# Optimization experiments

Hardware: AMD Instinct MI355X
Metric: run time of the kernel (lower is better)

The kernel has to match this reference:

```python
"""Hybrid bidirectional encoder trunk (Hymba-style parallel head groups).

Each layer: RMSNorm -> one combined input projection whose columns are split
between two head groups that read the same normalised input:
  group A: 2-D neighbourhood attention over the (ROWS x GRID_W) token grid,
           min(8, ROWS) x 16 clamped window, keys/values gathered per query row,
           learned per-head relative-position bias over the 2-D offset;
  group B: sliding-window grouped-query attention (|t - s| <= 128) with ALiBi
           distance penalty and a learned per-head sink logit, banded blocks;
-> per-group RMSNorm -> concat -> one output projection -> residual add.
Then RMSNorm -> gated MLP with a centred width-3 depthwise convolution between
the up-projection and the SiLU gate -> residual add. Final RMSNorm.

Inputs:  x_prompt (BATCH, SEQ, D_MODEL), x_sample (DEC_BATCH, DEC_SEQ, D_MODEL)
Outputs: y_prompt (BATCH, SEQ, D_MODEL), y_sample (DEC_BATCH, DEC_SEQ, D_MODEL)
"""
import math
import jax, jax.numpy as jnp
from jax import lax
import numpy as np

D_MODEL = 1024
BATCH = 1
SEQ = 16384
DEPTH = 2
DEC_BATCH = 2
DEC_SEQ = 16384

HEAD_DIM = 64
H_A = 8
D_A = H_A * HEAD_DIM
H_B = 8
H_KV = 2
GROUP = H_B // H_KV
D_B = H_B * HEAD_DIM
D_KV = H_KV * HEAD_DIM
D_MIX = D_A + D_B
W_IN_COLS = 3 * D_A + D_B + 2 * D_KV
GRID_W = 64
KH_MAX = 8
KW = 16
WINDOW = 128
BLOCK = 128
D_FF = 2816
CONV_W = 3
EPS = 1e-6


def rmsnorm(x, g):
    xf = x.astype(jnp.float32)
    inv = lax.rsqrt(jnp.mean(xf * xf, axis=-1, keepdims=True) + EPS)
    return (xf * inv).astype(x.dtype) * g


def neighbourhood_attention(q, k, v, rpb):
    B, T = q.shape[0], q.shape[1]
    rows = T // GRID_W
    kh = min(KH_MAX, rows)
    scale = 1.0 / math.sqrt(HEAD_DIM)
    q = q.reshape(B, rows, GRID_W, H_A, HEAD_DIM)
    k = k.reshape(B, rows, GRID_W, H_A, HEAD_DIM)
    v = v.reshape(B, rows, GRID_W, H_A, HEAD_DIM)
    cols = np.arange(GRID_W)
    col_start = np.clip(cols - KW // 2, 0, GRID_W - KW)
    col_idx = col_start[:, None] + np.arange(KW)
    dc = jnp.asarray(col_idx - cols[:, None] + (KW - 1))

    def row_step(r):
        rs = jnp.clip(r - kh // 2, 0, rows - kh)
        q_r = lax.dynamic_index_in_dim(q, r, axis=1, keepdims=False)
        k_w = lax.dynamic_slice_in_dim(k, rs, kh, axis=1)[:, :, col_idx]
        v_w = lax.dynamic_slice_in_dim(v, rs, kh, axis=1)[:, :, col_idx]
        dr = rs + jnp.arange(kh) - r + (KH_MAX - 1)
        bias = rpb[:, dr[:, None, None], dc[None]]
        bias = bias.transpose(0, 2, 1, 3).astype(jnp.float32)
        s = jnp.einsum('bqhd,brqwhd->bhqrw', q_r, k_w).astype(jnp.float32) * scale + bias[None]
        p = jax.nn.softmax(s.reshape(B, H_A, GRID_W, kh * KW), axis=-1)
        p = p.reshape(B, H_A, GRID_W, kh, KW).astype(v.dtype)
        return jnp.einsum('bhqrw,brqwhd->bqhd', p, v_w)

    out = lax.map(row_step, jnp.arange(rows))
    return out.transpose(1, 0, 2, 3, 4).reshape(B, T, D_A)


def sliding_window_attention(q, k, v, sinks):
    B, T = q.shape[0], q.shape[1]
    nb = T // BLOCK
    scale = 1.0 / math.sqrt(HEAD_DIM)
    slopes = jnp.exp2(-8.0 * jnp.arange(1, H_B + 1, dtype=jnp.float32) / H_B)
    slope = slopes.reshape(H_KV, GROUP)[None, :, :, None, None]
    sink = sinks.astype(jnp.float32).reshape(H_KV, GROUP)[None, :, :, None]
    q = q.reshape(B, nb, BLOCK, H_KV, GROUP, HEAD_DIM)
    pad = ((0, 0), (BLOCK, BLOCK), (0, 0), (0, 0))
    kp = jnp.pad(k, pad)
    vp = jnp.pad(v, pad)

    def block_step(i):
        q_i = lax.dynamic_index_in_dim(q, i, axis=1, keepdims=False)
        k_i = lax.dynamic_slice_in_dim(kp, i * BLOCK, 3 * BLOCK, axis=1)
        v_i = lax.dynamic_slice_in_dim(vp, i * BLOCK, 3 * BLOCK, axis=1)
        t = i * BLOCK + jnp.arange(BLOCK)
        s_pos = (i - 1) * BLOCK + jnp.arange(3 * BLOCK)
        dist = jnp.abs(t[:, None] - s_pos[None, :])
        valid = (dist <= WINDOW) & (s_pos >= 0)[None, :] & (s_pos < T)[None, :]
        logits = jnp.einsum('bqkgd,bskd->bkgqs', q_i, k_i).astype(jnp.float32) * scale
        logits = logits - slope * dist.astype(jnp.float32)
        logits = jnp.where(valid, logits, -jnp.inf)
        m = jnp.maximum(jnp.max(logits, axis=-1), sink)
        e = jnp.exp(logits - m[..., None])
        denom = jnp.sum(e, axis=-1) + jnp.exp(sink - m)
        p = (e / denom[..., None]).astype(v.dtype)
        return jnp.einsum('bkgqs,bskd->bqkgd', p, v_i).reshape(B, BLOCK, D_B)

    out = lax.map(block_step, jnp.arange(nb))
    return out.transpose(1, 0, 2, 3).reshape(B, T, D_B)


def dwconv3(u, w, b):
    up = jnp.pad(u, ((0, 0), (1, 1), (0, 0)))
    return up[:, :-2] * w[0] + up[:, 1:-1] * w[1] + up[:, 2:] * w[2] + b


def trunk(x, norm_mix, w_in, rpb, sinks, norm_grp, w_out, norm_ffn, w_up, conv_w, conv_b, w_down, norm_final):
    B, T = x.shape[0], x.shape[1]
    for l in range(DEPTH):
        h = rmsnorm(x, norm_mix[l])
        proj = h @ w_in[l]
        o = 0
        qa = proj[..., o:o + D_A].reshape(B, T, H_A, HEAD_DIM); o += D_A
        ka = proj[..., o:o + D_A].reshape(B, T, H_A, HEAD_DIM); o += D_A
        va = proj[..., o:o + D_A].reshape(B, T, H_A, HEAD_DIM); o += D_A
        qb = proj[..., o:o + D_B].reshape(B, T, H_B, HEAD_DIM); o += D_B
        kb = proj[..., o:o + D_KV].reshape(B, T, H_KV, HEAD_DIM); o += D_KV
        vb = proj[..., o:o + D_KV].reshape(B, T, H_KV, HEAD_DIM)
        out_a = neighbourhood_attention(qa, ka, va, rpb[l])
        out_b = sliding_window_attention(qb, kb, vb, sinks[l])
        out_a = rmsnorm(out_a, norm_grp[l, :D_A])
        out_b = rmsnorm(out_b, norm_grp[l, D_A:])
        x = x + jnp.concatenate([out_a, out_b], axis=-1) @ w_out[l]
        h = rmsnorm(x, norm_ffn[l])
        u = dwconv3(h @ w_up[l], conv_w[l], conv_b[l])
        gate, val = u[..., :D_FF], u[..., D_FF:]
        x = x + (jax.nn.silu(gate) * val) @ w_down[l]
    return rmsnorm(x, norm_final)


def setup_inputs(seed: int = 0) -> dict:
    key = jax.random.key(seed)
    ks = jax.random.split(key, 16)
    f32 = jnp.float32
    nrm = lambda k, shape, s: jax.random.normal(k, shape, f32) * s
    return {
        "x_prompt": nrm(ks[0], (BATCH, SEQ, D_MODEL), 1.0),
        "x_sample": nrm(ks[1], (DEC_BATCH, DEC_SEQ, D_MODEL), 1.0),
        "norm_mix": 1.0 + nrm(ks[2], (DEPTH, D_MODEL), 0.02),
        "w_in": nrm(ks[3], (DEPTH, D_MODEL, W_IN_COLS), D_MODEL ** -0.5),
        "rpb": nrm(ks[4], (DEPTH, H_A, 2 * KH_MAX - 1, 2 * KW - 1), 0.5),
        "sinks": nrm(ks[5], (DEPTH, H_B), 0.5),
        "norm_grp": 1.0 + nrm(ks[6], (DEPTH, D_MIX), 0.02),
        "w_out": nrm(ks[7], (DEPTH, D_MIX, D_MODEL), D_MIX ** -0.5),
        "norm_ffn": 1.0 + nrm(ks[8], (DEPTH, D_MODEL), 0.02),
        "w_up": nrm(ks[9], (DEPTH, D_MODEL, 2 * D_FF), D_MODEL ** -0.5),
        "conv_w": nrm(ks[10], (DEPTH, CONV_W, 2 * D_FF), CONV_W ** -0.5),
        "conv_b": nrm(ks[11], (DEPTH, 2 * D_FF), 0.02),
        "w_down": nrm(ks[12], (DEPTH, D_FF, D_MODEL), D_FF ** -0.5),
        "norm_final": 1.0 + nrm(ks[13], (D_MODEL,), 0.02),
    }


def reference(x_prompt, x_sample, norm_mix, w_in, rpb, sinks, norm_grp, w_out, norm_ffn, w_up, conv_w, conv_b, w_down, norm_final):
    y_prompt = trunk(x_prompt, norm_mix, w_in, rpb, sinks, norm_grp, w_out, norm_ffn, w_up, conv_w, conv_b, w_down, norm_final)
    y_sample = trunk(x_sample, norm_mix, w_in, rpb, sinks, norm_grp, w_out, norm_ffn, w_up, conv_w, conv_b, w_down, norm_final)
    return (y_prompt, y_sample)
```

## Files before the change

### kernel.hip

```cpp
#include <hip/hip_runtime.h>
#include <cstdio>
#include <cstdint>

#ifndef MK_N_LAUNCHES
#define MK_N_LAUNCHES 1
#endif

#ifndef REP_MASK
#define REP_MASK 0
#endif
#define LAS __attribute__((address_space(3)))
#define GAS __attribute__((address_space(1)))
typedef unsigned short bf16_t;
typedef short bf16x8 __attribute__((ext_vector_type(8)));
typedef short s16x4 __attribute__((ext_vector_type(4)));
typedef float f32x2 __attribute__((ext_vector_type(2)));
typedef float f32x4 __attribute__((ext_vector_type(4)));
typedef float f32x16 __attribute__((ext_vector_type(16)));
typedef unsigned u32x2 __attribute__((ext_vector_type(2)));
typedef unsigned u32x4 __attribute__((ext_vector_type(4)));
typedef __bf16 bf16x2_t __attribute__((ext_vector_type(2)));

constexpr int SEQ = 16384, NSEQ = 3, M = NSEQ * SEQ;
constexpr int D = 1024, NIN = 2304, DFF = 2816, NUP = 2 * DFF, DEPTH = 2;
constexpr int COL_QA = 0, COL_KA = 512, COL_VA = 1024, COL_QB = 1536, COL_KB = 2048, COL_VB = 2176;
constexpr float EPS = 1e-6f;
constexpr float LOG2E = 1.4426950408889634f;
constexpr float C2 = 0.125f * LOG2E;
#ifndef UP_WGM
#define UP_WGM 8
#endif
constexpr int UPM = 252;
constexpr int MP = M + NSEQ - 1;
constexpr int UP_NM = (MP + UPM - 1) / UPM;

constexpr size_t MiB = 1u << 20;
constexpr size_t WS_CTL = 0, CTL_ZERO_BYTES = 64 * 1024;
constexpr size_t W_IN_B = (size_t)NIN * D * 2, W_OUT_B = (size_t)D * D * 2, W_UP_B = (size_t)NUP * D * 2, W_DN_B = (size_t)D * DFF * 2;
constexpr size_t WS_W = 1 * MiB, W_LAYER_B = W_IN_B + W_OUT_B + W_UP_B + W_DN_B;
constexpr size_t WS_XB = 48 * MiB + 4096;
constexpr size_t WS_SSX = 146 * MiB, WS_SSA = 149 * MiB;
constexpr size_t WS_PROJ = 152 * MiB;
constexpr size_t WS_ATT = 368 * MiB;
constexpr size_t WS_HID = 152 * MiB;
constexpr size_t WS_END = 464 * MiB;
static_assert(WS_W + DEPTH * W_LAYER_B <= 48 * MiB && WS_XB + (size_t)(MP + 300) * D * 2 <= WS_SSX && WS_SSX + (size_t)M * 64 <= WS_SSA && WS_SSA + (size_t)M * 64 <= WS_PROJ, "ws map");
static_assert(WS_PROJ + (size_t)M * NIN * 2 <= WS_ATT && WS_ATT + (size_t)M * D * 2 <= WS_END && WS_HID + (size_t)M * DFF * 2 <= WS_END, "ws map");
constexpr int CW_BAR = 1024;

constexpr int RING_BYTES = 131072;
constexpr int MISC_OFF = RING_BYTES;
constexpr int TAB_OFF = RING_BYTES + 1024;
constexpr int TAB_BYTES = 26 * 1024;
constexpr int LDS_BYTES = TAB_OFF + TAB_BYTES;
constexpr int NWAVES = 8;

__device__ __forceinline__ unsigned cvtpk(float lo, float hi) { f32x2 v = {lo, hi}; bf16x2_t b = __builtin_convertvector(v, bf16x2_t); return __builtin_bit_cast(unsigned, b); }
__device__ __forceinline__ float wave_sum(float v) {
#pragma unroll
    for (int o = 1; o < 64; o <<= 1) v += __shfl_xor(v, o);
    return v;
}
__device__ __forceinline__ float dpp_shr1(float x) { return __int_as_float(__builtin_amdgcn_update_dpp(0, __float_as_int(x), 0x111, 0xf, 0xf, true)); }
__device__ __forceinline__ float dpp_shl1(float x) { return __int_as_float(__builtin_amdgcn_update_dpp(0, __float_as_int(x), 0x101, 0xf, 0xf, true)); }
__device__ __forceinline__ float swap_max(float v) { auto rr = __builtin_amdgcn_permlane32_swap(__float_as_uint(v), __float_as_uint(v), false, false); return fmaxf(__uint_as_float(rr[0]), __uint_as_float(rr[1])); }
__device__ __forceinline__ float swap_sum(float v) { auto rr = __builtin_amdgcn_permlane32_swap(__float_as_uint(v), __float_as_uint(v), false, false); return __uint_as_float(rr[0]) + __uint_as_float(rr[1]); }
#define LDS_WAIT() asm volatile("s_waitcnt lgkmcnt(0)" ::: "memory")
__device__ __forceinline__ void glds16(const void* gsrc, unsigned lds_dst) { unsigned keep;
    asm volatile("s_mov_b32 %0, m0\n\ts_mov_b32 m0, %2\n\ts_nop 0\n\tglobal_load_lds_dwordx4 %1, off\n\ts_mov_b32 m0, %0" : "=&s"(keep) : "v"(gsrc), "s"(lds_dst) : "memory"); }
#define VM_WAIT() asm volatile("s_waitcnt vmcnt(0)" ::: "memory")

namespace pg8 {
constexpr int BM = 256, BK = 64, HALF = 128, HTB = HALF * BK * 2, NXCD = 8, WGM = 8;
__host__ __device__ __forceinline__ int lds_byte(int r, int c) { const int st = (r >> 4) * 2 + (c >> 5), rr = r & 15, cc = c & 31, ob = rr * 64 + cc * 2; return st * 1024 + (ob ^ (((ob >> 9) & 1) << 5)); }
__host__ __device__ __forceinline__ void stage_rc(int b, int& R, int& C) { const int st = b / 1024, sb = b % 1024, swz = sb ^ (((sb >> 9) & 1) << 5); R = (st >> 1) * 16 + swz / 64; C = (st & 1) * 32 + (swz % 64) / 2; }
__host__ __device__ __forceinline__ int perm32(int rho) { const int n = rho >> 4, i = rho & 15; return 8 * (i >> 2) + 4 * n + (i & 3); }

struct Unit { int pm, pn; };
struct Gemm { const char* A; const char* Bt; int K; long a_tstep, a_hstep, b_tstep, b_hstep; int amap; long a_pad; };

struct StaticOrder {
    int nM, nN, nwg, G, c, wgm;
    __device__ void init(int nM_, int nN_, int G_, int c_, int wgm_ = WGM) { nM = nM_; nN = nN_; nwg = nM * nN; G = G_; c = c_; wgm = wgm_; }
    __device__ bool next(int i, Unit& u) const {
        const long L = (long)i * G + c; if (L >= nwg) return false;
        int wgid = (int)L; { const int q = nwg / NXCD, r = nwg % NXCD, xcd = wgid % NXCD, off = wgid / NXCD; wgid = (xcd < r ? xcd * (q + 1) : r * (q + 1) + (xcd - r) * q) + off; }
        const int nig = wgm * nN, gid = wgid / nig, fm = gid * wgm, gsz = (nM - fm) < wgm ? (nM - fm) : wgm;
        u.pm = fm + ((wgid % nig) % gsz); u.pn = (wgid % nig) / gsz; return true;
    }
};

template <class Epi, bool ALIGN_EPI>
__device__ __forceinline__ void gemm_phase(LAS unsigned char* lds, const Gemm g, const StaticOrder& S, const Epi& E) {
    int tid_ = threadIdx.x; asm volatile("" : "+v"(tid_));
    const int tid = tid_, wid = __builtin_amdgcn_readfirstlane(tid >> 6), lane = tid & 63, wr = wid >> 2, wc = wid & 3, fr = lane & 15, fq = lane >> 4;
    const int K = g.K, nt = K / BK;
    unsigned voffA[2], voffB[2];
#pragma unroll
    for (int i = 0; i < 2; ++i) { int R, C; stage_rc(tid * 16 + i * 8192, R, C); const int Rb = (R & ~31) + perm32(R & 31);
        const int Ra = g.amap ? (126 * (R >> 6) + 8 * (R & 15) + ((R >> 4) & 3)) : R;
        voffA[i] = (unsigned)(Ra * K + C) * 2u; voffB[i] = (unsigned)(Rb * K + C) * 2u; }
    const size_t kstep = (size_t)(BK * 2);
    const size_t ahs = (size_t)g.a_hstep, bhs = (size_t)g.b_hstep;
    const unsigned ldsw = (unsigned)wid * 1024u;
    const int aoff = lds_byte(wr * 64 + fr, fq * 8), boff = lds_byte(wc * 32 + fr, fq * 8);
#define PG8_SA(b, h) (((b) * 2 + (h)) * HTB)
#define PG8_SB(b, h) ((4 + (b) * 2 + (h)) * HTB)
#define PG8_STAGE(bufoff, gbase, voff) do { _Pragma("unroll") for (int _i = 0; _i < 2; ++_i) \
        __builtin_amdgcn_global_load_lds((const unsigned*)((const char*)(gbase) + (voff)[_i]), (LAS unsigned*)(lds + (bufoff) + ldsw + _i * 8192), 16, 0, 0); } while (0)
#define PG8_LDA(dst, b, h) do { _Pragma("unroll") for (int m = 0; m < 4; ++m) _Pragma("unroll") for (int k = 0; k < 2; ++k) dst[m][k] = *(const LAS bf16x8*)(lds + PG8_SA(b, h) + aoff + m * 2048 + k * 1024); } while (0)
#define PG8_LDB(dst, b, h) do { _Pragma("unroll") for (int n = 0; n < 2; ++n) _Pragma("unroll") for (int k = 0; k < 2; ++k) dst[n][k] = *(const LAS bf16x8*)(lds + PG8_SB(b, h) + boff + n * 2048 + k * 1024); } while (0)
#define PG8_MMA(ai, bj, At, Bt) do { __builtin_amdgcn_s_setprio(1); _Pragma("unroll") for (int m = 0; m < 4; ++m) _Pragma("unroll") for (int n = 0; n < 2; ++n) _Pragma("unroll") for (int k = 0; k < 2; ++k) \
        acc[ai][bj][m][n] = __builtin_amdgcn_mfma_f32_16x16x32_bf16(Bt[n][k], At[m][k], acc[ai][bj][m][n], 0, 0, 0); __builtin_amdgcn_s_setprio(0); } while (0)
#define PG8_WAIT_V(n) asm volatile("s_waitcnt vmcnt(" #n ")" ::: "memory")
#define PG8_WAIT_L(n) asm volatile("s_waitcnt lgkmcnt(" #n ")" ::: "memory")
#define PG8_BAR __builtin_amdgcn_s_barrier()
#define PG8_SCHED __builtin_amdgcn_sched_barrier(0)
    Unit cur, nxt; int ui = 0;
    if (!S.next(0, cur)) return;
    f32x4 acc[2][2][4][2];
#pragma unroll
    for (int a = 0; a < 2; ++a)
#pragma unroll
        for (int b = 0; b < 2; ++b)
#pragma unroll
            for (int m = 0; m < 4; ++m)
#pragma unroll
                for (int n = 0; n < 2; ++n) acc[a][b][m][n] = (f32x4){0.f, 0.f, 0.f, 0.f};
    bf16x8 At[4][2], B0[2][2], B1[2][2];
    const char* cA = g.A + (size_t)cur.pm * g.a_tstep + (size_t)(cur.pm >> 6) * g.a_pad; const char* cB = g.Bt + (size_t)cur.pn * g.b_tstep;
    if constexpr (Epi::HOOK) E.unit_start(cur, ui, wid, lane);
// ... 39 lines not shown
    }
    PG8_WAIT_V(0);
    if constexpr (!ALIGN_EPI) { if (wr == 0) PG8_BAR; }
    PG8_BAR;
#undef PG8_SA
#undef PG8_SB
#undef PG8_STAGE
#undef PG8_LDA
#undef PG8_LDB
#undef PG8_MMA
#undef PG8_WAIT_V
#undef PG8_WAIT_L
#undef PG8_BAR
#undef PG8_SCHED
}

struct EpiProj {
    static constexpr bool MIDK = false, HOOK = false;
    bf16_t* O; const LAS float* rs;
    __device__ __forceinline__ void operator()(const f32x4 (&acc)[2][2][4][2], const Unit& u, int ui, int wr, int wc, int fr, int fq) const {
        const float sct = (u.pn < 2 || u.pn == 6 || u.pn == 7) ? C2 : 1.0f;
        const LAS float* rsu = rs + ui * 256;
#pragma unroll
        for (int ai = 0; ai < 2; ++ai)
#pragma unroll
            for (int m = 0; m < 4; ++m) { const int row = ai * HALF + wr * 64 + m * 16 + fr; const float sc = rsu[row] * sct;
                bf16_t* rowp = O + (size_t)(u.pm * BM + row) * NIN + u.pn * BM + wc * 32 + 8 * fq;
#pragma unroll
                for (int bj = 0; bj < 2; ++bj) { const f32x4 v0 = acc[ai][bj][m][0] * sc, v1 = acc[ai][bj][m][1] * sc;
                    u32x4 w; w.x = cvtpk(v0[0], v0[1]); w.y = cvtpk(v0[2], v0[3]); w.z = cvtpk(v1[0], v1[1]); w.w = cvtpk(v1[2], v1[3]);
                    *(u32x4*)(rowp + bj * HALF) = w; } }
    }
};
__device__ __forceinline__ float bf_lo(unsigned w) { return __uint_as_float(w << 16); }
__device__ __forceinline__ float bf_hi(unsigned w) { return __uint_as_float(w & 0xffff0000u); }
template <bool GRP> struct EpiRes {
    static constexpr bool MIDK = GRP, HOOK = false;
    bf16_t* xb; float* ssx; const LAS f32x2* rs2;
    __device__ __forceinline__ void midk(f32x4 (&acc)[2][2][4][2], int ui, int wr, int fr) const {
        const LAS f32x2* rsu = rs2 + ui * 256;
#pragma unroll
        for (int ai = 0; ai < 2; ++ai)
#pragma unroll
            for (int m = 0; m < 4; ++m) { const float ra = rsu[ai * HALF + wr * 64 + m * 16 + fr].x;
#pragma unroll
                for (int bj = 0; bj < 2; ++bj)
#pragma unroll
                    for (int n = 0; n < 2; ++n) acc[ai][bj][m][n] *= ra; }
    }
    __device__ __forceinline__ void operator()(const f32x4 (&acc)[2][2][4][2], const Unit& u, int ui, int wr, int wc, int fr, int fq) const {
        const int row0 = wr * 64 + fr, col0 = u.pn * BM + wc * 32 + 8 * fq;
        GAS bf16_t* xp0 = (GAS bf16_t*)xb + (size_t)(u.pm * BM + (u.pm >> 6) + row0) * D + col0;
        GAS float* sp = (GAS float*)ssx + (size_t)(u.pm * BM + row0) * 16 + u.pn * 4 + wc;
        const LAS f32x2* rsu = rs2 + ui * 256 + row0;
        u32x4 rw[2][4][2];
#pragma unroll
        for (int ai = 0; ai < 2; ++ai)
#pragma unroll
            for (int m = 0; m < 4; ++m)
#pragma unroll
                for (int bj = 0; bj < 2; ++bj) rw[ai][m][bj] = *(const GAS u32x4*)(xp0 + (size_t)(ai * HALF + m * 16) * D + bj * HALF);
        GAS bf16_t* xp = xp0;
#pragma unroll
        for (int ai = 0; ai < 2; ++ai)
#pragma unroll
            for (int m = 0; m < 4; ++m) {
                float sc = 1.0f; if constexpr (GRP) sc = rsu[ai * HALF + m * 16].y;
                float ss = 0.f;
#pragma unroll
                for (int bj = 0; bj < 2; ++bj) {
                    const u32x4 r = rw[ai][m][bj];
                    const f32x4 r0 = (f32x4){bf_lo(r.x), bf_hi(r.x), bf_lo(r.y), bf_hi(r.y)}, r1 = (f32x4){bf_lo(r.z), bf_hi(r.z), bf_lo(r.w), bf_hi(r.w)};
                    const f32x4 v0 = r0 + acc[ai][bj][m][0] * sc, v1 = r1 + acc[ai][bj][m][1] * sc;
                    u32x4 w; w.x = cvtpk(v0[0], v0[1]); w.y = cvtpk(v0[2], v0[3]); w.z = cvtpk(v1[0], v1[1]); w.w = cvtpk(v1[2], v1[3]);
                    *(GAS u32x4*)(xp + bj * HALF) = w;
                    ss += (v0[0] * v0[0] + v0[1] * v0[1]) + (v0[2] * v0[2] + v0[3] * v0[3]) + (v1[0] * v1[0] + v1[1] * v1[1]) + (v1[2] * v1[2] + v1[3] * v1[3]); }
                ss += __shfl_xor(ss, 16); ss += __shfl_xor(ss, 32);
                if (fq == 0) *sp = ss;
                const int adv = (m == 3) ? (HALF - 48) : 16;
                xp += (size_t)adv * D; sp += adv * 16;
                asm volatile("" : "+v"(xp), "+v"(sp)); }
    }
};
struct EpiUp {
    static constexpr bool MIDK = false, HOOK = true;
    bf16_t* hid; const float* cw; const float* cb; const LAS float* rs; LAS unsigned char* cbuf;
    __device__ __forceinline__ void unit_start(const Unit& u, int ui, int wid, int lane) const {
        if (wid < 4) { const int a = 2 * wid + (lane >> 5);
            const float* src = ((a & 3) < 3 ? cw + (size_t)(a & 3) * NUP : cb) + (a >= 4 ? DFF : 0) + u.pn * HALF + (lane & 31) * 4;
            glds16(src, (unsigned)__builtin_amdgcn_readfirstlane((unsigned)(uintptr_t)cbuf + (unsigned)((ui & 1) * 4096 + wid * 1024))); }
    }
    __device__ __forceinline__ void operator()(const f32x4 (&acc)[2][2][4][2], const Unit& u, int ui, int wr, int wc, int fr, int fq) const {
        const LAS float* rsu = rs + ui * 256 + wr * 64 + fr;
        float inv[8];
#pragma unroll
        for (int q = 0; q < 8; ++q) inv[q] = rsu[(q >> 2) * HALF + (q & 3) * 16];
        const int p0 = UPM * u.pm - 1 + 126 * wr + 8 * fr;
        const int cg = u.pn * HALF + wc * 32 + 8 * fq;
#pragma unroll
        for (int n = 0; n < 2; ++n) {
            const int c0 = cg + 4 * n;
            const LAS float* wl = (const LAS float*)(cbuf + (ui & 1) * 4096) + wc * 32 + 8 * fq + 4 * n;
            const f32x4 w0g = *(const LAS f32x4*)(wl), w1g = *(const LAS f32x4*)(wl + 128), w2g = *(const LAS f32x4*)(wl + 256), bg = *(const LAS f32x4*)(wl + 384);
            const f32x4 w0v = *(const LAS f32x4*)(wl + 512), w1v = *(const LAS f32x4*)(wl + 640), w2v = *(const LAS f32x4*)(wl + 768), bv = *(const LAS f32x4*)(wl + 896);
            unsigned pk[8][2];
#pragma unroll
            for (int ep = 0; ep < 2; ++ep) {
                float rr[2][8];
#pragma unroll
                for (int e2 = 0; e2 < 2; ++e2) { const int e = 2 * ep + e2;
                    float xg[8], xv[8];
#pragma unroll
                    for (int q = 0; q < 8; ++q) { xg[q] = acc[q >> 2][0][q & 3][n][e] * inv[q]; xv[q] = acc[q >> 2][1][q & 3][n][e] * inv[q]; }
                    const float ug0 = dpp_shr1(xg[7]), uv0 = dpp_shr1(xv[7]), dg7 = dpp_shl1(xg[0]), dv7 = dpp_shl1(xv[0]);
#pragma unroll
                    for (int q = 0; q < 8; ++q) {
                        const float ug = q ? xg[q ? q - 1 : 0] : ug0, uv = q ? xv[q ? q - 1 : 0] : uv0, dg = (q < 7) ? xg[q < 7 ? q + 1 : 7] : dg7, dv = (q < 7) ? xv[q < 7 ? q + 1 : 7] : dv7;
                        const float gc = __builtin_fmaf(w0g[e], ug, __builtin_fmaf(w1g[e], xg[q], __builtin_fmaf(w2g[e], dg, bg[e])));
                        const float vc = __builtin_fmaf(w0v[e], uv, __builtin_fmaf(w1v[e], xv[q], __builtin_fmaf(w2v[e], dv, bv[e])));
                        const float sg = gc * __builtin_amdgcn_rcpf(1.0f + __builtin_amdgcn_exp2f(-LOG2E * gc));
                        rr[e2][q] = sg * vc; }
                }
#pragma unroll
                for (int q = 0; q < 8; ++q) pk[q][ep] = cvtpk(rr[0][q], rr[1][q]);
                __builtin_amdgcn_sched_barrier(0);
            }
#pragma unroll
            for (int q = 0; q < 8; ++q) { const int j = 8 * fr + q; int p = p0 + q; asm volatile("" : "+v"(p));
                const int tok = p - (p > SEQ ? 1 : 0) - (p > 2 * SEQ + 1 ? 1 : 0);
                if (j >= 1 && j <= 126 && p < MP && p != SEQ && p != 2 * SEQ + 1) { u32x2 w; w.x = pk[q][0]; w.y = pk[q][1]; *(GAS u32x2*)((GAS bf16_t*)hid + (size_t)tok * DFF + c0) = w; } }
            __builtin_amdgcn_sched_barrier(0);
        }
    }
};
}

namespace att {
constexpr int PITCH = NIN * 2;
constexpr int SLOT = 16384;
__device__ __forceinline__ float quad_max(float v) {
    auto a = __builtin_amdgcn_permlane16_swap(__float_as_uint(v), __float_as_uint(v), false, false); v = fmaxf(__uint_as_float(a[0]), __uint_as_float(a[1]));
    auto b = __builtin_amdgcn_permlane32_swap(__float_as_uint(v), __float_as_uint(v), false, false); return fmaxf(__uint_as_float(b[0]), __uint_as_float(b[1])); }
__device__ __forceinline__ float quad_sum(float v) {
    auto a = __builtin_amdgcn_permlane16_swap(__float_as_uint(v), __float_as_uint(v), false, false); v = __uint_as_float(a[0]) + __uint_as_float(a[1]);
    auto b = __builtin_amdgcn_permlane32_swap(__float_as_uint(v), __float_as_uint(v), false, false); return __uint_as_float(b[0]) + __uint_as_float(b[1]); }
#define WJ(j) ((j) == 0 ? 0 : (j) == 1 ? 8 : (j) == 2 ? 24 : 32)
template <int MODE>
__device__ __forceinline__ void block_unit(LAS unsigned char* ring, const bf16_t* proj, bf16_t* attn, float* ssa, int lane_, int wave,
                                           int ktok0, int nT, int kcol, int vcol, int act0, int actn,
                                           int qtok0, int half, int qcol, const LAS float* rpbh, int dr0, float slope2, float sink2, int outcol, int sscol) {
    int lane = lane_; asm volatile("" : "+v"(lane));
    const int qi = lane & 15, g = lane >> 4;
    const int rl = lane >> 3, cl = lane & 7;
    const char* kg = (const char*)(proj + (size_t)ktok0 * NIN + kcol) + (size_t)(8 * wave + rl) * PITCH + ((cl ^ ((4 * (wave & 1) + (lane >> 4)) & 7)) << 4);
    const char* vg = (const char*)(proj + (size_t)ktok0 * NIN + vcol) + (size_t)(8 * wave + rl) * PITCH + ((cl ^ (2 * (lane >> 4))) << 4);
    const unsigned ring0 = (unsigned)(uintptr_t)ring + (unsigned)wave * 1024u;
#define DMA_TILE(t) do { const unsigned sl_ = (unsigned)__builtin_amdgcn_readfirstlane(ring0 + (unsigned)((t) % 3) * SLOT); \
        glds16(kg + (size_t)(t) * 64 * PITCH, sl_); glds16(vg + (size_t)(t) * 64 * PITCH, sl_ + 8192u); } while (0)
    DMA_TILE(0); if (nT > 1) DMA_TILE(1);
    bf16x8 qf[2][2];
#pragma unroll
    for (int jj = 0; jj < 2; ++jj)
#pragma unroll
        for (int ks = 0; ks < 2; ++ks) qf[jj][ks] = *(const GAS bf16x8*)((const GAS bf16_t*)proj + (size_t)(qtok0 + 16 * jj + qi) * NIN + qcol + 32 * ks + 8 * g);
    __builtin_amdgcn_s_waitcnt(0x0F70);
    f32x4 o[2][4];
// ... 155 lines not shown
    __syncthreads();
    if (threadIdx.x == 0) {
        unsigned* bar = b.bar;
        __builtin_amdgcn_s_waitcnt(0);
        unsigned nloc = b.st[0], nx = b.st[1];
        if (nloc == 0u) { xcd_barrier_complete(bar, b.x, nloc, nx); b.st[0] = nloc; b.st[1] = nx; }
        const unsigned old = xb_add(&bar[XB_XSUB(b.x)], 1u);
        const unsigned gen = old / nloc;
        if (old + 1u == (gen + 1u) * nloc) {
            __builtin_amdgcn_fence(__ATOMIC_RELEASE, "agent");
            asm volatile("s_waitcnt vmcnt(0)" ::: "memory");
            const unsigned og = xb_add(&bar[XB_TOP], 1u);
            const unsigned tg = og / nx;
            if (og + 1u == (tg + 1u) * nx) xb_add(&bar[XB_TOPGEN], 1u);
            else XB_SPIN(xb_ld(&bar[XB_TOPGEN]) == tg, bar);
            __builtin_amdgcn_fence(__ATOMIC_ACQUIRE, "agent");
            xb_add(&bar[XB_XGEN(b.x)], 1u);
            asm volatile("s_waitcnt vmcnt(0)" ::: "memory");
        } else {
            XB_SPIN(xb_ld(&bar[XB_XGEN(b.x)]) == gen, bar);
            __builtin_amdgcn_fence(__ATOMIC_ACQUIRE, "agent");
            asm volatile("s_waitcnt vmcnt(0)" ::: "memory");
        }
    }
    __syncthreads();
}

struct Args { const float* in[14]; float* out; unsigned char* ws; int ph_lo, ph_hi, li, pad; };
constexpr int N_PHASES = 2 + 5 * DEPTH;

__device__ __forceinline__ void transpose_item(const float* W, const float* gain, int K, int N, bf16_t* WT, LAS float* scr, int item, int lane) {
    const int nblk = N / 32, kb = item / nblk, nb = item % nblk, k0 = 64 * kb, n0 = 32 * nb;
#pragma unroll 8
    for (int i = 0; i < 32; ++i) { const int kk = 2 * i + (lane >> 5); const float gk = gain ? gain[k0 + kk] : 1.0f; scr[kk * 33 + (lane & 31)] = W[(size_t)(k0 + kk) * N + n0 + (lane & 31)] * gk; }
    LDS_WAIT(); asm volatile("" ::: "memory");
    const int c = lane & 7;
#pragma unroll
    for (int j = 0; j < 4; ++j) { const int n = (lane >> 3) + 8 * j; const LAS float* s = scr + (8 * c) * 33 + n;
        u32x4 o; o.x = cvtpk(s[0 * 33], s[1 * 33]); o.y = cvtpk(s[2 * 33], s[3 * 33]); o.z = cvtpk(s[4 * 33], s[5 * 33]); o.w = cvtpk(s[6 * 33], s[7 * 33]);
        *(u32x4*)(WT + (size_t)(n0 + n) * K + k0 + 8 * c) = o; }
    LDS_WAIT(); asm volatile("" ::: "memory");
}

__global__ void __launch_bounds__(NWAVES * 64, 2) fwd_kernel(Args args) {
    extern __shared__ __attribute__((aligned(16))) unsigned char lds_raw[];
    LAS unsigned char* lds = (LAS unsigned char*)lds_raw;
    volatile LAS unsigned* MISC = (volatile LAS unsigned*)(lds + MISC_OFF);
    const int G = gridDim.x; const int bx = blockIdx.x; const int vcu = (G % 8 == 0) ? (bx % 8) * (G / 8) + bx / 8 : bx;
    unsigned char* ws = args.ws;
    unsigned* ctl = (unsigned*)(ws + WS_CTL);
    const float* x_p = args.in[0]; const float* x_s = args.in[1];
    const float* norm_mix = args.in[2]; const float* w_in = args.in[3]; const float* rpb = args.in[4]; const float* sinks = args.in[5];
    const float* norm_grp = args.in[6]; const float* w_out = args.in[7]; const float* norm_ffn = args.in[8]; const float* w_up = args.in[9];
    const float* conv_w = args.in[10]; const float* conv_b = args.in[11]; const float* w_down = args.in[12]; const float* norm_final = args.in[13];
    float* out = args.out;
    bf16_t* XB = (bf16_t*)(ws + WS_XB); float* SSX = (float*)(ws + WS_SSX); float* SSA = (float*)(ws + WS_SSA);
    bf16_t* PROJ = (bf16_t*)(ws + WS_PROJ); bf16_t* ATT = (bf16_t*)(ws + WS_ATT); bf16_t* HID = (bf16_t*)(ws + WS_HID);

    for (int u = threadIdx.x; u < 256; u += NWAVES * 64) ((LAS unsigned*)(lds + MISC_OFF))[u] = 0u;
    __syncthreads();
    XcdBarrier bar; bar.bar = ctl + CW_BAR; bar.x = 0; bar.st = nullptr;
    if (MK_N_LAUNCHES == 1) bar = xcd_barrier_post(ctl + CW_BAR, MISC + 8);
    const int lo = args.ph_lo, hi_ph = args.ph_hi;
#define PHASE_IDS int tid_ = threadIdx.x; asm volatile("" : "+v"(tid_)); const int tid = tid_, lane = tid & 63, wave = __builtin_amdgcn_readfirstlane(tid >> 6); const int gw = vcu * NWAVES + wave, NGW = G * NWAVES; (void)lane; (void)gw; (void)NGW
#ifndef PH_MASK
#define PH_MASK 0x7f
#endif
#define KIND(k) ((k) == 0 ? 0 : ((k) == N_PHASES - 1 ? 6 : 1 + ((k) - 1) % 5))
#define IN(k) (((PH_MASK >> KIND(k)) & 1) && lo <= (k) && (k) < hi_ph)
#define SEAM(k) do { if (IN(k) && IN((k) + 1)) xcd_barrier(bar); } while (0)

    for (int rep = 0; rep <= ((REP_MASK >> 0) & 1); ++rep) if (IN(0)) {
        PHASE_IDS;
        LAS float* scr = (LAS float*)(lds + wave * 16384);
        constexpr int I_IN = (D / 64) * (NIN / 32), I_OUT = (D / 64) * (D / 32), I_UP = (D / 64) * (NUP / 32), I_DN = (DFF / 64) * (D / 32), I_L = I_IN + I_OUT + I_UP + I_DN;
        for (int it = gw; it < DEPTH * I_L; it += NGW) {
            const int l = it / I_L; int r = it % I_L;
            unsigned char* wl = ws + WS_W + (size_t)l * W_LAYER_B;
            if (r < I_IN) { transpose_item(w_in + (size_t)l * D * NIN, norm_mix + l * D, D, NIN, (bf16_t*)wl, scr, r, lane); continue; } r -= I_IN;
            if (r < I_OUT) { transpose_item(w_out + (size_t)l * D * D, norm_grp + l * D, D, D, (bf16_t*)(wl + W_IN_B), scr, r, lane); continue; } r -= I_OUT;
            if (r < I_UP) { transpose_item(w_up + (size_t)l * D * NUP, norm_ffn + l * D, D, NUP, (bf16_t*)(wl + W_IN_B + W_OUT_B), scr, r, lane); continue; } r -= I_UP;
            transpose_item(w_down + (size_t)l * DFF * D, nullptr, DFF, D, (bf16_t*)(wl + W_IN_B + W_OUT_B + W_UP_B), scr, r, lane);
        }
        for (int m = gw; m < M; m += NGW) {
            const float* xr = (m < SEQ) ? x_p + (size_t)m * D : x_s + (size_t)(m - SEQ) * D;
            f32x4 v[4]; float s = 0.f;
#pragma unroll
            for (int j = 0; j < 4; ++j) { v[j] = *(const f32x4*)(xr + 4 * lane + 256 * j); s += (v[j][0] * v[j][0] + v[j][1] * v[j][1]) + (v[j][2] * v[j][2] + v[j][3] * v[j][3]); }
            s = wave_sum(s);
#pragma unroll
            for (int j = 0; j < 4; ++j) { u32x2 w; w.x = cvtpk(v[j][0], v[j][1]); w.y = cvtpk(v[j][2], v[j][3]); *(u32x2*)(XB + (size_t)(m + m / SEQ) * D + 4 * lane + 256 * j) = w; }
            if (lane < 16) SSX[(size_t)m * 16 + lane] = s * (1.0f / 16.0f);
        }
        for (int z = gw; z < 3 + 300; z += NGW) {
            const long prow = (z == 0) ? -1 : (z == 1) ? SEQ : (z == 2) ? 2 * SEQ + 1 : (long)MP + (z - 3);
#pragma unroll
            for (int j = 0; j < 4; ++j) *(u32x2*)(XB + prow * D + 4 * lane + 256 * j) = (u32x2){0u, 0u};
        }
    }
    SEAM(0);

    for (int l = 0; l < DEPTH; ++l) {
        const int pb = 1 + 5 * l;
        const unsigned char* wl = ws + WS_W + (size_t)l * W_LAYER_B;
        const char* Win_t = (const char*)wl; const char* Wout_t = (const char*)(wl + W_IN_B); const char* Wup_t = (const char*)(wl + W_IN_B + W_OUT_B); const char* Wdn_t = (const char*)(wl + W_IN_B + W_OUT_B + W_UP_B);

        for (int rep = 0; rep <= ((REP_MASK >> 1) & 1); ++rep) if (IN(pb)) {
            PHASE_IDS;
            pg8::StaticOrder S; S.init(M / 256, NIN / 256, G, bx);
            LAS float* tab = (LAS float*)(lds + TAB_OFF);
            { pg8::Unit u; for (int i = tid >> 8; S.next(i, u); i += 2) { const int row = tid & 255; const float* p = SSX + (size_t)(u.pm * 256 + row) * 16;
                const f32x4 a = *(const f32x4*)p, b = *(const f32x4*)(p + 4), c = *(const f32x4*)(p + 8), d = *(const f32x4*)(p + 12);
                const float s = ((a[0] + a[1]) + (a[2] + a[3])) + ((b[0] + b[1]) + (b[2] + b[3])) + ((c[0] + c[1]) + (c[2] + c[3])) + ((d[0] + d[1]) + (d[2] + d[3]));
                tab[i * 256 + row] = 1.0f / sqrtf(s * (1.0f / D) + EPS); } }
            __syncthreads();
            pg8::Gemm g{(const char*)XB, Win_t, D, 256L * D * 2, 128L * D * 2, 256L * D * 2, 128L * D * 2, 0, (long)D * 2};
            pg8::EpiProj E{PROJ, tab};
            pg8::gemm_phase<pg8::EpiProj, true>(lds, g, S, E);
        }
        SEAM(pb);

        for (int rep = 0; rep <= ((REP_MASK >> 2) & 1); ++rep) if (IN(pb + 1)) {
            PHASE_IDS;
            LAS float* tab = (LAS float*)(lds + TAB_OFF);
            for (int i = tid; i < 8 * 15 * 32; i += NWAVES * 64) { const int h = i / 480, rem = i % 480, dr = rem >> 5, o = rem & 31;
                tab[i] = (o < 31) ? rpb[((size_t)(l * 8 + h) * 15 + dr) * 31 + o] * LOG2E : 0.f; }
            __syncthreads();
            for (int rp = 0; rp <= ((REP_MASK >> 8) & 1); ++rp)
            for (int n = vcu; n < 1536; n += G) {
                const int r4 = n & 63, h = (n >> 6) & 7, sq = n >> 9; const int r0 = 4 * r4, r = r0 + (wave >> 1);
                const int rs0 = min(max(r0 - 4, 0), 248), rs3 = min(max(r0 - 1, 0), 248), rs = min(max(r - 4, 0), 248);
                att::block_unit<0>(lds, PROJ, ATT, SSA, lane, wave, sq * SEQ + rs0 * 64, rs3 + 8 - rs0, COL_KA + h * 64, COL_VA + h * 64, rs - rs0, 8,
                                   sq * SEQ + r * 64 + 32 * (wave & 1), wave & 1, COL_QA + h * 64, tab + h * 480, rs - r + 7, 0.f, 0.f, h * 64, h);
            }
            for (int rp = 0; rp <= ((REP_MASK >> 9) & 1); ++rp)
            for (int n = vcu; n < 1536; n += G) {
                const int tt = n & 255, kvh = (n >> 8) & 1, sq = n >> 9; const int hb = 4 * kvh + (wave >> 1), t0 = 64 * tt;
                const int u_lo = max(t0 - 128, 0), u_hi = min(t0 + 192, SEQ);
                const float slope2 = __builtin_amdgcn_exp2f(-(float)(hb + 1)) * LOG2E; const float sink2 = sinks[l * 8 + hb] * LOG2E;
                att::block_unit<1>(lds, PROJ, ATT, SSA, lane, wave, sq * SEQ + u_lo, (u_hi - u_lo) >> 6, COL_KB + kvh * 64, COL_VB + kvh * 64, 0, (u_hi - u_lo) >> 6,
                                   sq * SEQ + t0 + 32 * (wave & 1), wave & 1, COL_QB + hb * 64, nullptr, 0, slope2, sink2, 512 + hb * 64, 8 + hb);
            }
            __syncthreads();
        }
        SEAM(pb + 1);

        if (IN(pb + 2)) {
            PHASE_IDS;
            pg8::StaticOrder S; S.init(M / 256, D / 256, G, bx);
            LAS f32x2* tab = (LAS f32x2*)(lds + TAB_OFF);
            { pg8::Unit u; for (int i = tid >> 8; S.next(i, u); i += 2) { const int row = tid & 255; const float* p = SSA + (size_t)(u.pm * 256 + row) * 16;
                const f32x4 a = *(const f32x4*)p, b = *(const f32x4*)(p + 4), c = *(const f32x4*)(p + 8), d = *(const f32x4*)(p + 12);
                const float sa = ((a[0] + a[1]) + (a[2] + a[3])) + ((b[0] + b[1]) + (b[2] + b[3])), sb = ((c[0] + c[1]) + (c[2] + c[3])) + ((d[0] + d[1]) + (d[2] + d[3]));
                const float ia = 1.0f / sqrtf(sa * (1.0f / 512.f) + EPS), ib = 1.0f / sqrtf(sb * (1.0f / 512.f) + EPS);
                tab[i * 256 + row] = (f32x2){ia / ib, ib}; } }
            __syncthreads();
            pg8::Gemm g{(const char*)ATT, Wout_t, D, 256L * D * 2, 128L * D * 2, 256L * D * 2, 128L * D * 2, 0, 0L};
            pg8::EpiRes<true> E{XB, SSX, tab};
            pg8::gemm_phase<pg8::EpiRes<true>, true>(lds, g, S, E);
        }
        SEAM(pb + 2);

        for (int rep = 0; rep <= ((REP_MASK >> 4) & 1); ++rep) if (IN(pb + 3)) {
            PHASE_IDS;
            pg8::StaticOrder S; S.init(UP_NM, DFF / 128, G, bx, UP_WGM);
            LAS float* tab = (LAS float*)(lds + TAB_OFF);
            { pg8::Unit u; for (int i = tid >> 8; S.next(i, u); i += 2) { const int row = tid & 255; const int ai = row >> 7, wr = (row >> 6) & 1, m = (row >> 4) & 3, fr = row & 15;
                const int pp = UPM * u.pm - 1 + 126 * wr + 8 * fr + 4 * ai + m; float v = 0.f;
                const int tok = pp - (pp > SEQ ? 1 : 0) - (pp > 2 * SEQ + 1 ? 1 : 0);
                if (pp >= 0 && pp < MP && pp != SEQ && pp != 2 * SEQ + 1) { const float* p = SSX + (size_t)tok * 16;
                    const f32x4 a = *(const f32x4*)p, b = *(const f32x4*)(p + 4), c = *(const f32x4*)(p + 8), d = *(const f32x4*)(p + 12);
                    const float s = ((a[0] + a[1]) + (a[2] + a[3])) + ((b[0] + b[1]) + (b[2] + b[3])) + ((c[0] + c[1]) + (c[2] + c[3])) + ((d[0] + d[1]) + (d[2] + d[3]));
                    v = 1.0f / sqrtf(s * (1.0f / D) + EPS); }
                tab[i * 256 + row] = v; } }
            __syncthreads();
            pg8::Gemm g{(const char*)(XB - D), Wup_t, D, (long)UPM * D * 2, 4L * D * 2, 128L * D * 2, (long)DFF * D * 2, 1, 0L};
            pg8::EpiUp E{HID, conv_w + (size_t)l * 3 * NUP, conv_b + (size_t)l * NUP, tab, lds + TAB_OFF + 18 * 1024};
            pg8::gemm_phase<pg8::EpiUp, true>(lds, g, S, E);
        }
        SEAM(pb + 3);

        if (IN(pb + 4)) {
            PHASE_IDS;
            pg8::StaticOrder S; S.init(M / 256, D / 256, G, bx);
            pg8::Gemm g{(const char*)HID, Wdn_t, DFF, 256L * DFF * 2, 128L * DFF * 2, 256L * DFF * 2, 128L * DFF * 2, 0, 0L};
            pg8::EpiRes<false> E{XB, SSX, nullptr};
            pg8::gemm_phase<pg8::EpiRes<false>, true>(lds, g, S, E);
        }
        SEAM(pb + 4);
    }

    for (int rep = 0; rep <= ((REP_MASK >> 6) & 1); ++rep) if (IN(N_PHASES - 1)) {
        PHASE_IDS;
        for (int m = gw; m < M; m += NGW) {
            float s = SSX[(size_t)m * 16 + (lane & 15)];
            s += __shfl_xor(s, 1); s += __shfl_xor(s, 2); s += __shfl_xor(s, 4); s += __shfl_xor(s, 8);
            const float inv = 1.0f / sqrtf(s * (1.0f / D) + EPS);
            const GAS bf16_t* xr = (const GAS bf16_t*)XB + (size_t)(m + m / SEQ) * D; GAS float* orow = (GAS float*)out + (size_t)m * D;
#pragma unroll
            for (int j = 0; j < 2; ++j) { const u32x4 rw = *(const GAS u32x4*)(xr + 8 * lane + 512 * j);
                const f32x4 g0 = *(const GAS f32x4*)((const GAS float*)norm_final + 8 * lane + 512 * j), g1 = *(const GAS f32x4*)((const GAS float*)norm_final + 8 * lane + 512 * j + 4);
                const f32x4 v0 = (f32x4){pg8::bf_lo(rw.x), pg8::bf_hi(rw.x), pg8::bf_lo(rw.y), pg8::bf_hi(rw.y)}, v1 = (f32x4){pg8::bf_lo(rw.z), pg8::bf_hi(rw.z), pg8::bf_lo(rw.w), pg8::bf_hi(rw.w)};
                *(GAS f32x4*)(orow + 8 * lane + 512 * j) = v0 * inv * g0; *(GAS f32x4*)(orow + 8 * lane + 512 * j + 4) = v1 * inv * g1; }
        }
    }
#undef IN
#undef SEAM
}

extern "C" void kernel_launch(void* const* d_in, const int* in_sizes, int n_in, void* d_out, int out_size, void* d_ws, size_t ws_size, hipStream_t stream) {
    static int grid = 0;
    if (grid == 0) {
        if (n_in != 14 || in_sizes[0] != SEQ * D || in_sizes[1] != 2 * SEQ * D || out_size != M * D || ws_size < WS_END) {
            fprintf(stderr, "kernel_launch: unexpected shapes (n_in %d, in0 %d, in1 %d, out %d, ws %zu; need ws >= %zu); nothing launched\n", n_in, n_in > 0 ? in_sizes[0] : -1, n_in > 1 ? in_sizes[1] : -1, out_size, ws_size, (size_t)WS_END);
            grid = -1; return; }
        int dev = 0, cus = 0;
        if (hipGetDevice(&dev) != hipSuccess || hipDeviceGetAttribute(&cus, hipDeviceAttributeMultiprocessorCount, dev) != hipSuccess) { fprintf(stderr, "kernel_launch: device query failed\n"); grid = -1; return; }
        if (hipFuncSetAttribute((const void*)fwd_kernel, hipFuncAttributeMaxDynamicSharedMemorySize, LDS_BYTES) != hipSuccess) { fprintf(stderr, "kernel_launch: hipFuncSetAttribute failed\n"); grid = -1; return; }
        int per_cu = 0;
        if (hipOccupancyMaxActiveBlocksPerMultiprocessor(&per_cu, (const void*)fwd_kernel, NWAVES * 64, LDS_BYTES) != hipSuccess || per_cu < 1)
            fprintf(stderr, "kernel_launch: note: occupancy query reports %d workgroups per CU\n", per_cu);
        (void)hipGetLastError();
        grid = cus;
    }
    if (grid < 0) return;
    if (hipMemsetAsync((char*)d_ws + WS_CTL, 0, CTL_ZERO_BYTES, stream) != hipSuccess) { fprintf(stderr, "kernel_launch: memset failed\n"); return; }
    Args a{};
    for (int i = 0; i < 14; ++i) a.in[i] = (const float*)d_in[i];
    a.out = (float*)d_out; a.ws = (unsigned char*)d_ws;
    if (MK_N_LAUNCHES == 1) {
        a.ph_lo = 0; a.ph_hi = N_PHASES; a.li = 0;
        hipLaunchKernelGGL(fwd_kernel, dim3(grid), dim3(NWAVES * 64), LDS_BYTES, stream, a);
    } else {
        for (int p = 0; p < N_PHASES; ++p) { a.ph_lo = p; a.ph_hi = p + 1; a.li = p; hipLaunchKernelGGL(fwd_kernel, dim3(grid), dim3(NWAVES * 64), LDS_BYTES, stream, a); }
    }
    const hipError_t le = hipPeekAtLastError();
    if (le != hipSuccess) fprintf(stderr, "kernel_launch: launch failed: %s\n", hipGetErrorName(le));
}
```

Baseline: 2.806 ms.

## Fuse final RMSNorm into last down-projection epilogue via cross-tile row-sum exchange

For the last layer, the down-projection GEMM epilogue now adds the residual, computes per-row partial sums of squares, and publishes them to a global slot buffer. It then waits on a per-row-block atomic counter until all four column tiles have contributed, and writes the normalised fp32 output directly. This removes the separate final-norm phase, its grid barrier, and the round trip of the residual stream through memory. The cost is a spin-wait dependency between tiles that must be co-resident to make progress. The input-conversion loop and the fallback final-norm loop are also batched to four rows per wave to issue more loads in flight.

Result: no change. 2.761 ms (-1.6%).

```diff
diff --git a/kernel.hip b/kernel.hip
--- a/kernel.hip
+++ b/kernel.hip
@@ -35,7 +35,7 @@
 constexpr int UP_NM = (MP + UPM - 1) / UPM;
 
 constexpr size_t MiB = 1u << 20;
-constexpr size_t WS_CTL = 0, CTL_ZERO_BYTES = 64 * 1024;
+constexpr size_t WS_CTL = 0, CTL_ZERO_BYTES = 128 * 1024;
 constexpr size_t W_IN_B = (size_t)NIN * D * 2, W_OUT_B = (size_t)D * D * 2, W_UP_B = (size_t)NUP * D * 2, W_DN_B = (size_t)D * DFF * 2;
 constexpr size_t WS_W = 1 * MiB, W_LAYER_B = W_IN_B + W_OUT_B + W_UP_B + W_DN_B;
 constexpr size_t WS_XB = 48 * MiB + 4096;
@@ -47,6 +47,11 @@
 static_assert(WS_W + DEPTH * W_LAYER_B <= 48 * MiB && WS_XB + (size_t)(MP + 300) * D * 2 <= WS_SSX && WS_SSX + (size_t)M * 64 <= WS_SSA && WS_SSA + (size_t)M * 64 <= WS_PROJ, "ws map");
 static_assert(WS_PROJ + (size_t)M * NIN * 2 <= WS_ATT && WS_ATT + (size_t)M * D * 2 <= WS_END && WS_HID + (size_t)M * DFF * 2 <= WS_END, "ws map");
 constexpr int CW_BAR = 1024;
+constexpr int CW_CNT = 4608;
+constexpr size_t WS_XSLOT = 47 * MiB;
+#ifndef FUSE_FINAL
+#define FUSE_FINAL 1
+#endif
 
 constexpr int RING_BYTES = 131072;
 constexpr int MISC_OFF = RING_BYTES;
@@ -252,6 +257,65 @@
                 asm volatile("" : "+v"(xp), "+v"(sp)); }
     }
 };
+struct EpiFin {
+    static constexpr bool MIDK = false, HOOK = false;
+    const bf16_t* xb; float* out; const float* gfin; float* xslot; unsigned* cnt; LAS unsigned char* scr;
+    __device__ __forceinline__ void operator()(f32x4 (&acc)[2][2][4][2], const Unit& u, int ui, int wr, int wc, int fr, int fq) const {
+        const int tid = threadIdx.x, lane = tid & 63;
+        const int row0 = wr * 64 + fr, col0 = u.pn * BM + wc * 32 + 8 * fq;
+        const GAS bf16_t* xp0 = (const GAS bf16_t*)xb + (size_t)(u.pm * BM + (u.pm >> 6) + row0) * D + col0;
+        LAS float* P = (LAS float*)scr; LAS float* S = (LAS float*)(scr + 4096); volatile LAS unsigned* flag = (volatile LAS unsigned*)(scr + 5120);
+        u32x4 rw[2][4][2];
+#pragma unroll
+        for (int ai = 0; ai < 2; ++ai)
+#pragma unroll
+            for (int m = 0; m < 4; ++m)
+#pragma unroll
+                for (int bj = 0; bj < 2; ++bj) rw[ai][m][bj] = *(const GAS u32x4*)(xp0 + (size_t)(ai * HALF + m * 16) * D + bj * HALF);
+#pragma unroll
+        for (int ai = 0; ai < 2; ++ai)
+#pragma unroll
+            for (int m = 0; m < 4; ++m) { float ss = 0.f;
+#pragma unroll
+                for (int bj = 0; bj < 2; ++bj) { const u32x4 r = rw[ai][m][bj];
+                    acc[ai][bj][m][0] += (f32x4){bf_lo(r.x), bf_hi(r.x), bf_lo(r.y), bf_hi(r.y)}; acc[ai][bj][m][1] += (f32x4){bf_lo(r.z), bf_hi(r.z), bf_lo(r.w), bf_hi(r.w)};
+                    const f32x4 v0 = acc[ai][bj][m][0], v1 = acc[ai][bj][m][1];
+                    ss += (v0[0] * v0[0] + v0[1] * v0[1]) + (v0[2] * v0[2] + v0[3] * v0[3]) + (v1[0] * v1[0] + v1[1] * v1[1]) + (v1[2] * v1[2] + v1[3] * v1[3]); }
+                ss += __shfl_xor(ss, 16); ss += __shfl_xor(ss, 32);
+                if (fq == 0) P[(ai * HALF + row0 + m * 16) * 4 + wc] = ss; }
+        asm volatile("s_waitcnt lgkmcnt(0)" ::: "memory"); __builtin_amdgcn_s_barrier(); asm volatile("" ::: "memory");
+        GAS float* slot = (GAS float*)xslot + ((size_t)u.pm * 256) * 4;
+        if (tid < 256) { const f32x4 p = *(const LAS f32x4*)(P + tid * 4);
+            __hip_atomic_store(slot + tid * 4 + u.pn, (p[0] + p[1]) + (p[2] + p[3]), __ATOMIC_RELAXED, __HIP_MEMORY_SCOPE_AGENT); }
+        asm volatile("s_waitcnt vmcnt(0)" ::: "memory"); __builtin_amdgcn_s_barrier(); asm volatile("" ::: "memory");
+        if (tid == 0) {
+            __hip_atomic_fetch_add(cnt + 64 * u.pm, 1u, __ATOMIC_RELAXED, __HIP_MEMORY_SCOPE_AGENT);
+            unsigned sp = 0, ok = 1;
+            while (__hip_atomic_load(cnt + 64 * u.pm, __ATOMIC_RELAXED, __HIP_MEMORY_SCOPE_AGENT) < 4u) { __builtin_amdgcn_s_sleep(2); if (++sp > (1u << 22)) { ok = 0; break; } }
+            __builtin_amdgcn_fence(__ATOMIC_ACQUIRE, "agent");
+            flag[0] = ok;
+        }
+        asm volatile("s_waitcnt vmcnt(0) lgkmcnt(0)" ::: "memory"); __builtin_amdgcn_s_barrier(); asm volatile("" ::: "memory");
+        if (tid < 256) { float t = 0.f;
+#pragma unroll
+            for (int k = 0; k < 4; ++k) t += __hip_atomic_load(slot + tid * 4 + k, __ATOMIC_RELAXED, __HIP_MEMORY_SCOPE_AGENT);
+            S[tid] = (flag[0] != 0u) ? 1.0f / sqrtf(t * (1.0f / D) + EPS) : __builtin_nanf(""); }
+        asm volatile("s_waitcnt vmcnt(0) lgkmcnt(0)" ::: "memory"); __builtin_amdgcn_s_barrier(); asm volatile("" ::: "memory");
+        f32x4 g0[2], g1[2];
+#pragma unroll
+        for (int bj = 0; bj < 2; ++bj) { g0[bj] = *(const GAS f32x4*)((const GAS float*)gfin + col0 + bj * HALF); g1[bj] = *(const GAS f32x4*)((const GAS float*)gfin + col0 + bj * HALF + 4); }
+        GAS float* op = (GAS float*)out + (size_t)(u.pm * BM + row0) * D + col0;
+#pragma unroll
+        for (int ai = 0; ai < 2; ++ai)
+#pragma unroll
+            for (int m = 0; m < 4; ++m) { const float iv = S[ai * HALF + row0 + m * 16];
+#pragma unroll
+                for (int bj = 0; bj < 2; ++bj) { *(GAS f32x4*)(op + bj * HALF) = acc[ai][bj][m][0] * iv * g0[bj]; *(GAS f32x4*)(op + bj * HALF + 4) = acc[ai][bj][m][1] * iv * g1[bj]; }
+                const int adv = (m == 3) ? (HALF - 48) : 16; op += (size_t)adv * D; asm volatile("" : "+v"(op)); }
+        asm volatile("s_waitcnt lgkmcnt(0)" ::: "memory"); __builtin_amdgcn_s_barrier(); asm volatile("" ::: "memory");
+        (void)lane;
+    }
+};
 struct EpiUp {
     static constexpr bool MIDK = false, HOOK = true;
     bf16_t* hid; const float* cw; const float* cb; const LAS float* rs; LAS unsigned char* cbuf;
@@ -573,15 +637,20 @@
             if (r < I_UP) { transpose_item(w_up + (size_t)l * D * NUP, norm_ffn + l * D, D, NUP, (bf16_t*)(wl + W_IN_B + W_OUT_B), scr, r, lane); continue; } r -= I_UP;
             transpose_item(w_down + (size_t)l * DFF * D, nullptr, DFF, D, (bf16_t*)(wl + W_IN_B + W_OUT_B + W_UP_B), scr, r, lane);
         }
-        for (int m = gw; m < M; m += NGW) {
-            const float* xr = (m < SEQ) ? x_p + (size_t)m * D : x_s + (size_t)(m - SEQ) * D;
-            f32x4 v[4]; float s = 0.f;
-#pragma unroll
-            for (int j = 0; j < 4; ++j) { v[j] = *(const f32x4*)(xr + 4 * lane + 256 * j); s += (v[j][0] * v[j][0] + v[j][1] * v[j][1]) + (v[j][2] * v[j][2] + v[j][3] * v[j][3]); }
-            s = wave_sum(s);
-#pragma unroll
-            for (int j = 0; j < 4; ++j) { u32x2 w; w.x = cvtpk(v[j][0], v[j][1]); w.y = cvtpk(v[j][2], v[j][3]); *(u32x2*)(XB + (size_t)(m + m / SEQ) * D + 4 * lane + 256 * j) = w; }
-            if (lane < 16) SSX[(size_t)m * 16 + lane] = s * (1.0f / 16.0f);
+        for (int m0 = 4 * gw; m0 < M; m0 += 4 * NGW) {
+            f32x4 v[4][4];
+#pragma unroll
+            for (int r = 0; r < 4; ++r) { const int m = m0 + r; const GAS float* xr = (m < SEQ) ? (const GAS float*)x_p + (size_t)m * D : (const GAS float*)x_s + (size_t)(m - SEQ) * D;
+#pragma unroll
+                for (int j = 0; j < 4; ++j) v[r][j] = *(const GAS f32x4*)(xr + 4 * lane + 256 * j); }
+#pragma unroll
+            for (int r = 0; r < 4; ++r) { const int m = m0 + r; float s = 0.f;
+#pragma unroll
+                for (int j = 0; j < 4; ++j) s += (v[r][j][0] * v[r][j][0] + v[r][j][1] * v[r][j][1]) + (v[r][j][2] * v[r][j][2] + v[r][j][3] * v[r][j][3]);
+                s = wave_sum(s);
+#pragma unroll
+                for (int j = 0; j < 4; ++j) { u32x2 w; w.x = cvtpk(v[r][j][0], v[r][j][1]); w.y = cvtpk(v[r][j][2], v[r][j][3]); *(GAS u32x2*)((GAS bf16_t*)XB + (size_t)(m + m / SEQ) * D + 4 * lane + 256 * j) = w; }
+                if (lane < 16) ((GAS float*)SSX)[(size_t)m * 16 + lane] = s * (1.0f / 16.0f); }
         }
         for (int z = gw; z < 3 + 300; z += NGW) {
             const long prow = (z == 0) ? -1 : (z == 1) ? SEQ : (z == 2) ? 2 * SEQ + 1 : (long)MP + (z - 3);
@@ -675,24 +744,38 @@
             PHASE_IDS;
             pg8::StaticOrder S; S.init(M / 256, D / 256, G, bx);
             pg8::Gemm g{(const char*)HID, Wdn_t, DFF, 256L * DFF * 2, 128L * DFF * 2, 256L * DFF * 2, 128L * DFF * 2, 0, 0L};
-            pg8::EpiRes<false> E{XB, SSX, nullptr};
-            pg8::gemm_phase<pg8::EpiRes<false>, true>(lds, g, S, E);
-        }
-        SEAM(pb + 4);
-    }
-
-    for (int rep = 0; rep <= ((REP_MASK >> 6) & 1); ++rep) if (IN(N_PHASES - 1)) {
+            if (l == DEPTH - 1 && FUSE_FINAL) {
+                pg8::EpiFin E{XB, out, norm_final, (float*)(ws + WS_XSLOT), ctl + CW_CNT, lds + TAB_OFF};
+                pg8::gemm_phase<pg8::EpiFin, true>(lds, g, S, E);
+            } else {
+                pg8::EpiRes<false> E{XB, SSX, nullptr};
+                pg8::gemm_phase<pg8::EpiRes<false>, true>(lds, g, S, E);
+            }
+        }
+        if (!(FUSE_FINAL && l == DEPTH - 1)) SEAM(pb + 4);
+    }
+
+    if (!FUSE_FINAL) for (int rep = 0; rep <= ((REP_MASK >> 6) & 1); ++rep) if (IN(N_PHASES - 1)) {
         PHASE_IDS;
-        for (int m = gw; m < M; m += NGW) {
-            float s = SSX[(size_t)m * 16 + (lane & 15)];
-            s += __shfl_xor(s, 1); s += __shfl_xor(s, 2); s += __shfl_xor(s, 4); s += __shfl_xor(s, 8);
-            const float inv = 1.0f / sqrtf(s * (1.0f / D) + EPS);
-            const GAS bf16_t* xr = (const GAS bf16_t*)XB + (size_t)(m + m / SEQ) * D; GAS float* orow = (GAS float*)out + (size_t)m * D;
-#pragma unroll
-            for (int j = 0; j < 2; ++j) { const u32x4 rw = *(const GAS u32x4*)(xr + 8 * lane + 512 * j);
-                const f32x4 g0 = *(const GAS f32x4*)((const GAS float*)norm_final + 8 * lane + 512 * j), g1 = *(const GAS f32x4*)((const GAS float*)norm_final + 8 * lane + 512 * j + 4);
-                const f32x4 v0 = (f32x4){pg8::bf_lo(rw.x), pg8::bf_hi(rw.x), pg8::bf_lo(rw.y), pg8::bf_hi(rw.y)}, v1 = (f32x4){pg8::bf_lo(rw.z), pg8::bf_hi(rw.z), pg8::bf_lo(rw.w), pg8::bf_hi(rw.w)};
-                *(GAS f32x4*)(orow + 8 * lane + 512 * j) = v0 * inv * g0; *(GAS f32x4*)(orow + 8 * lane + 512 * j + 4) = v1 * inv * g1; }
+        for (int m0 = 4 * gw; m0 < M; m0 += 4 * NGW) {
+            u32x4 rw[4][2]; float sv[4];
+#pragma unroll
+            for (int r = 0; r < 4; ++r) { const int m = m0 + r; const GAS bf16_t* xr = (const GAS bf16_t*)XB + (size_t)(m + m / SEQ) * D;
+                sv[r] = ((const GAS float*)SSX)[(size_t)m * 16 + (lane & 15)];
+#pragma unroll
+                for (int j = 0; j < 2; ++j) rw[r][j] = *(const GAS u32x4*)(xr + 8 * lane + 512 * j); }
+            f32x4 g0[2], g1[2];
+#pragma unroll
+            for (int j = 0; j < 2; ++j) { g0[j] = *(const GAS f32x4*)((const GAS float*)norm_final + 8 * lane + 512 * j); g1[j] = *(const GAS f32x4*)((const GAS float*)norm_final + 8 * lane + 512 * j + 4); }
+#pragma unroll
+            for (int r = 0; r < 4; ++r) { const int m = m0 + r; float s = sv[r];
+                s += __shfl_xor(s, 1); s += __shfl_xor(s, 2); s += __shfl_xor(s, 4); s += __shfl_xor(s, 8);
+                const float inv = 1.0f / sqrtf(s * (1.0f / D) + EPS);
+                GAS float* orow = (GAS float*)out + (size_t)m * D;
+#pragma unroll
+                for (int j = 0; j < 2; ++j) { const u32x4 w = rw[r][j];
+                    const f32x4 v0 = (f32x4){pg8::bf_lo(w.x), pg8::bf_hi(w.x), pg8::bf_lo(w.y), pg8::bf_hi(w.y)}, v1 = (f32x4){pg8::bf_lo(w.z), pg8::bf_hi(w.z), pg8::bf_lo(w.w), pg8::bf_hi(w.w)};
+                    *(GAS f32x4*)(orow + 8 * lane + 512 * j) = v0 * inv * g0[j]; *(GAS f32x4*)(orow + 8 * lane + 512 * j + 4) = v1 * inv * g1[j]; } }
         }
     }
 #undef IN
```
